# Performance work log

Measured on AMD Instinct MI355X. Metric: run time of the kernel, lower is better.

## Reference

```python
import math
import jax
import jax.numpy as jnp
from jax import lax
import numpy as np

D_MODEL = 2048
BATCH = 8
SEQ = 4096
DEPTH = 4

HEAD_DIM = 128
REL_HEADS = 8
A_HEADS = REL_HEADS
A_KV_HEADS = 2
A_WINDOW = 128
B_HEADS = 8
C_HEADS = REL_HEADS
C_KV_GROUPS = 2
CMP_BLOCK = 32
CMP_STRIDE = 16
CMP_HIDDEN = 256
SEL_BLOCK = 64
N_SELECT = 8
C_WINDOW = 512
D_HEADS = 8
D_CONV = 4
GDN_CHUNK = 64
NUM_BUCKETS = 32
MAX_DISTANCE = 128
D_FF = 11 * D_MODEL // 4
FFN_CONV = 3
Q_BLOCK = 128
EPS = 1e-6
NEG_INF = -1e30
FORCE_SCORE = 1e9
SCALE = HEAD_DIM ** -0.5
EVEN_WIDTH = (A_HEADS + B_HEADS) * HEAD_DIM
ODD_WIDTH = (C_HEADS + D_HEADS) * HEAD_DIM
EVEN_SPLITS = (A_HEADS * HEAD_DIM, A_KV_HEADS * HEAD_DIM, A_KV_HEADS * HEAD_DIM,
               B_HEADS * HEAD_DIM, B_HEADS * HEAD_DIM, B_HEADS * HEAD_DIM, B_HEADS)
ODD_SPLITS = ((C_HEADS * HEAD_DIM,) + (C_KV_GROUPS * HEAD_DIM,) * 6 + (3 * C_HEADS,)
              + (D_HEADS * HEAD_DIM,) * 3 + (D_HEADS, D_HEADS, D_HEADS * HEAD_DIM))
EVEN_COLS = sum(EVEN_SPLITS)
ODD_COLS = sum(ODD_SPLITS)


def rmsnorm(x, g):
    xf = x.astype(jnp.float32)
    y = xf * lax.rsqrt(jnp.mean(xf * xf, axis=-1, keepdims=True) + EPS)
    return (y * g.astype(jnp.float32)).astype(x.dtype)


def l2norm(x):
    return x * lax.rsqrt(jnp.sum(x * x, axis=-1, keepdims=True) + EPS)


def split_cols(x, sizes):
    cuts = [int(c) for c in np.cumsum(sizes)[:-1]]
    return jnp.split(x, cuts, axis=-1)


def causal_dwconv(x, w):
    width, t = w.shape[0], x.shape[1]
    xp = jnp.pad(x, ((0, 0), (width - 1, 0), (0, 0)))
    return sum(xp[:, j:j + t] * w[j] for j in range(width))


def masked_softmax(logits, mask):
    p = jax.nn.softmax(jnp.where(mask, logits, NEG_INF), axis=-1)
    return jnp.where(mask, p, 0.0)


def t5_bucket(dist):
    max_exact = NUM_BUCKETS // 2
    n = jnp.maximum(dist, 0)
    log_ratio = jnp.log(jnp.maximum(n, 1).astype(jnp.float32) / max_exact) / math.log(MAX_DISTANCE / max_exact)
    large = jnp.minimum(max_exact + (log_ratio * (NUM_BUCKETS - max_exact)).astype(jnp.int32), NUM_BUCKETS - 1)
    return jnp.where(n < max_exact, n, large)


def banded_blocks(x, window):
    bsz, t = x.shape[:2]
    nb, nprev = t // Q_BLOCK, window // Q_BLOCK
    xp = jnp.pad(x, ((0, 0), (window, 0), (0, 0), (0, 0))).reshape(bsz, nb + nprev, Q_BLOCK, *x.shape[2:])
    return jnp.concatenate([xp[:, s:s + nb] for s in range(nprev + 1)], axis=2)


def banded_mask_bias(rel_bias, window, nb):
    span = window + Q_BLOCK
    kl = jnp.arange(span)
    dist = jnp.arange(Q_BLOCK)[:, None] + window - kl[None, :]
    kpos = jnp.arange(nb)[:, None, None] * Q_BLOCK - window + kl
    mask = (dist >= 0) & (dist < window) & (kpos >= 0)
    bias = rel_bias[t5_bucket(dist)].transpose(2, 0, 1)
    return mask, bias


def swa_sink_attention(q, k, v, sinks, rel_bias):
    bsz, t, _ = q.shape
    nb = t // Q_BLOCK
    g, r = A_KV_HEADS, A_HEADS // A_KV_HEADS
    qb = q.reshape(bsz, nb, Q_BLOCK, g, r, HEAD_DIM)
    kb = banded_blocks(k.reshape(bsz, t, g, HEAD_DIM), A_WINDOW)
    vb = banded_blocks(v.reshape(bsz, t, g, HEAD_DIM), A_WINDOW)
    mask, bias = banded_mask_bias(rel_bias, A_WINDOW, nb)
    logits = (jnp.einsum('bnqgrd,bnkgd->bgrnqk', qb, kb).astype(jnp.float32) * SCALE
              + bias.reshape(g, r, 1, Q_BLOCK, -1).astype(jnp.float32))
    logits = jnp.where(mask, logits, NEG_INF)
    sink = sinks.astype(jnp.float32).reshape(g, r, 1, 1, 1)
    m = jnp.maximum(logits.max(axis=-1, keepdims=True), sink)
    e = jnp.where(mask, jnp.exp(logits - m), 0.0)
    p = e / (e.sum(axis=-1, keepdims=True) + jnp.exp(sink - m))
    o = jnp.einsum('bgrnqk,bnkgd->bnqgrd', p.astype(v.dtype), vb)
    return o.reshape(bsz, t, A_HEADS * HEAD_DIM)


def forgetting_attention(q, k, v, f_logit):
    bsz, t, _ = q.shape
    nb = t // Q_BLOCK
    heads = lambda a: a.reshape(bsz, t, B_HEADS, HEAD_DIM).transpose(0, 2, 1, 3)
    q, k, v = heads(q), heads(k), heads(v)
    c = jnp.cumsum(jax.nn.log_sigmoid(f_logit.astype(jnp.float32)), axis=1).transpose(0, 2, 1)
    qb = jnp.moveaxis(q.reshape(bsz, B_HEADS, nb, Q_BLOCK, HEAD_DIM), 2, 0)
    cb = jnp.moveaxis(c.reshape(bsz, B_HEADS, nb, Q_BLOCK), 2, 0)
    kpos = jnp.arange(t)

    def block(args):
        i, qi, ci = args
        qpos = i * Q_BLOCK + jnp.arange(Q_BLOCK)
        logits = (jnp.einsum('bhqd,bhkd->bhqk', qi, k).astype(jnp.float32) * SCALE
                  + ci[..., None] - c[:, :, None, :])
        p = masked_softmax(logits, kpos[None, :] <= qpos[:, None])
        return jnp.einsum('bhqk,bhkd->bhqd', p.astype(v.dtype), v)

    o = lax.map(block, (jnp.arange(nb), qb, cb))
    return o.transpose(1, 0, 3, 2, 4).reshape(bsz, t, B_HEADS * HEAD_DIM)


def compress_tokens(x, pe, w1, w2):
    bsz, t, g, d = x.shape
    ratio = CMP_BLOCK // CMP_STRIDE
    n_cmp = t // CMP_STRIDE - ratio + 1
    chunks = x.reshape(bsz, t // CMP_STRIDE, CMP_STRIDE, g, d)
    blocks = jnp.concatenate([chunks[:, m:m + n_cmp] for m in range(ratio)], axis=2) + pe[:, None, :]
    flat = blocks.transpose(0, 1, 3, 2, 4).reshape(bsz, n_cmp, g, CMP_BLOCK * d)
    return jax.nn.gelu(flat @ w1) @ w2


def nsa_attention(q, k_cmp, v_cmp, k_sel, v_sel, k_win, v_win, gate_logits, cmp_pos, cmp_w1, cmp_w2, rel_bias):
    bsz, t, _ = q.shape
    g, r = C_KV_GROUPS, C_HEADS // C_KV_GROUPS
    nb = t // Q_BLOCK
    kv = lambda a: a.reshape(bsz, t, g, HEAD_DIM)
    kc = compress_tokens(kv(k_cmp), cmp_pos[0], cmp_w1[0], cmp_w2[0])
    vc = compress_tokens(kv(v_cmp), cmp_pos[1], cmp_w1[1], cmp_w2[1])
    cmp_end = jnp.arange(kc.shape[1]) * CMP_STRIDE + CMP_BLOCK - 1
    n_sb = t // SEL_BLOCK
    n_sel = min(N_SELECT, n_sb)
    ks = kv(k_sel).reshape(bsz, n_sb, SEL_BLOCK, g, HEAD_DIM).transpose(0, 3, 1, 2, 4)
    vs = kv(v_sel).reshape(bsz, n_sb, SEL_BLOCK, g, HEAD_DIM).transpose(0, 3, 1, 2, 4)
    kw = banded_blocks(kv(k_win), C_WINDOW)
    vw = banded_blocks(kv(v_win), C_WINDOW)
    mask_w, bias_w = banded_mask_bias(rel_bias, C_WINDOW, nb)
    bias_w = bias_w.reshape(g, r, Q_BLOCK, -1).astype(jnp.float32)
    tab = rel_bias.T.reshape(g, r, NUM_BUCKETS).astype(jnp.float32)
    gates = jax.nn.sigmoid(gate_logits.astype(jnp.float32)).reshape(bsz, nb, Q_BLOCK, 3, g, r)
    qb = q.reshape(bsz, nb, Q_BLOCK, g, r, HEAD_DIM)
    b_ar = jnp.arange(bsz)[:, None, None, None]
    g_ar = jnp.arange(g)[None, :, None, None]
    ratio = CMP_BLOCK // CMP_STRIDE
    n_chunk = t // CMP_STRIDE
    sel_ids = jnp.arange(n_sb)

    def block(args):
        i, qi, kwi, vwi, mwi, gi = args
        qpos = i * Q_BLOCK + jnp.arange(Q_BLOCK)
        lc = jnp.einsum('bqgrd,bcgd->bgrqc', qi, kc).astype(jnp.float32) * SCALE
        pc = masked_softmax(lc, cmp_end[None, :] <= qpos[:, None])
        o_cmp = jnp.einsum('bgrqc,bcgd->bqgrd', pc.astype(vc.dtype), vc)
        imp = jnp.pad(pc.sum(axis=2), ((0, 0), (0, 0), (0, 0), (ratio - 1, ratio - 1)))
        chunk = sum(imp[..., m:m + n_chunk] for m in range(ratio))
        blk = chunk.reshape(bsz, g, Q_BLOCK, n_sb, SEL_BLOCK // CMP_STRIDE).sum(-1)
        cur = (qpos // SEL_BLOCK)[:, None]
        forced = (sel_ids == 0) | (sel_ids == cur) | (sel_ids == cur - 1)
        score = jnp.where(forced, FORCE_SCORE, jnp.where(sel_ids > cur, -FORCE_SCORE, blk))
        _, idx = lax.top_k(score, n_sel)
        k_g = ks[b_ar, g_ar, idx].reshape(bsz, g, Q_BLOCK, n_sel * SEL_BLOCK, HEAD_DIM)
        v_g = vs[b_ar, g_ar, idx].reshape(bsz, g, Q_BLOCK, n_sel * SEL_BLOCK, HEAD_DIM)
        kpos = (idx[..., None] * SEL_BLOCK + jnp.arange(SEL_BLOCK)).reshape(bsz, g, Q_BLOCK, -1)
        dist = qpos[:, None] - kpos
        bias_s = jnp.moveaxis(tab[g_ar, :, t5_bucket(dist)], -1, 2)
        ls = jnp.einsum('bqgrd,bgqkd->bgrqk', qi, k_g).astype(jnp.float32) * SCALE + bias_s
        ps = masked_softmax(ls, (dist >= 0)[:, :, None])
        o_sel = jnp.einsum('bgrqk,bgqkd->bqgrd', ps.astype(v_g.dtype), v_g)
        lw = jnp.einsum('bqgrd,bkgd->bgrqk', qi, kwi).astype(jnp.float32) * SCALE + bias_w
        pw = masked_softmax(lw, mwi)
        o_win = jnp.einsum('bgrqk,bkgd->bqgrd', pw.astype(vwi.dtype), vwi)
        out = (gi[:, :, 0, :, :, None] * o_cmp + gi[:, :, 1, :, :, None] * o_sel
               + gi[:, :, 2, :, :, None] * o_win)
        return out.astype(q.dtype)

    mv = lambda a: jnp.moveaxis(a, 1, 0)
    o = lax.map(block, (jnp.arange(nb), mv(qb), mv(kw), mv(vw), mask_w, mv(gates)))
    return jnp.moveaxis(o, 0, 1).reshape(bsz, t, C_HEADS * HEAD_DIM)


def gated_deltanet(q, k, v, beta_logit, a, z, conv_w, a_log, dt_bias, norm_g):
    dtype = q.dtype
    bsz, t, _ = q.shape
    h, d, c = D_HEADS, HEAD_DIM, GDN_CHUNK
    n = t // c
    f32 = jnp.float32
    qkv = jax.nn.silu(causal_dwconv(jnp.concatenate([q, k, v], axis=-1), conv_w)).astype(f32)
    q, k, v = jnp.split(qkv, 3, axis=-1)
    chunked = lambda x: x.reshape(bsz, n, c, h, d).transpose(0, 3, 1, 2, 4)
    q = l2norm(chunked(q)) * SCALE
    k = l2norm(chunked(k))
    v = chunked(v)
    beta = jax.nn.sigmoid(beta_logit.astype(f32)).reshape(bsz, n, c, h).transpose(0, 3, 1, 2)
    g = -jnp.exp(a_log.astype(f32)) * jax.nn.softplus(a.astype(f32) + dt_bias.astype(f32))
    gam = jnp.cumsum(g.reshape(bsz, n, c, h).transpose(0, 3, 1, 2), axis=-1)
    causal = jnp.tril(jnp.ones((c, c), bool))
    strict = jnp.tril(jnp.ones((c, c), bool), -1)
    diff = gam[..., :, None] - gam[..., None, :]
    decay = jnp.where(causal, jnp.exp(jnp.where(causal, diff, 0.0)), 0.0)
    k_beta = k * beta[..., None]
    m = jnp.eye(c, dtype=f32) + jnp.where(strict, jnp.einsum('bhnid,bhnjd->bhnij', k_beta, k) * decay, 0.0)
    u = lax.linalg.triangular_solve(m, v * beta[..., None], left_side=True, lower=True, unit_diagonal=True)
    w = lax.linalg.triangular_solve(m, k_beta * jnp.exp(gam)[..., None], left_side=True, lower=True, unit_diagonal=True)

    def step(state, inp):
        qc, kc, uc, wc, dc, gc = inp
# ... rest of the reference not shown
```

## Files before the change

kernel.hip:

```cpp
#define MIXERS 3
#define N_LAUNCH_MODE 1
#include <hip/hip_runtime.h>
#include <cstdio>
#include <cstdint>

#define LAS __attribute__((address_space(3)))
typedef unsigned short bf16_t;
typedef short bf16x8 __attribute__((ext_vector_type(8)));
typedef short s16x4 __attribute__((ext_vector_type(4)));
typedef float f32x2 __attribute__((ext_vector_type(2)));
typedef float f32x4 __attribute__((ext_vector_type(4)));
typedef float f32x16 __attribute__((ext_vector_type(16)));
typedef unsigned u32x2 __attribute__((ext_vector_type(2)));
typedef unsigned u32x4 __attribute__((ext_vector_type(4)));

constexpr int NB = 8, T = 4096, M = NB * T, D = 2048, HD = 128;
constexpr int EV_N = 4616, EV_NP = 4864, OD_N = 6696, OD_NP = 6912, FF = 5632, FF2 = 11264;
constexpr int MH = M / 2;
constexpr int NTHR = 512, NWAVE = 8;
constexpr int LDS_BYTES = 159744;
constexpr int LDS_BARW = LDS_BYTES - 16;
constexpr float EPS = 1e-6f;
constexpr float SCALE = 0.08838834764831845f;
constexpr float INV_SCALE = 11.313708498984761f;
// ... 854 lines not shown
                float sk = bflo(k.x) * bflo(k.x) + bfhi(k.x) * bfhi(k.x) + bflo(k.y) * bflo(k.y) + bfhi(k.y) * bfhi(k.y) + bflo(k.z) * bflo(k.z) + bfhi(k.z) * bfhi(k.z) + bflo(k.w) * bflo(k.w) + bfhi(k.w) * bfhi(k.w);
                sq = row16_sum(sq); sk = row16_sum(sk);
                mq = fmaxf(mq, sq); mk = fmaxf(mk, sk); }
        }
#pragma unroll
        for (int o = 16; o < 64; o <<= 1) { mq = fmaxf(mq, shx(mq, o)); mk = fmaxf(mk, shx(mk, o)); }
        if ((tid & 63) == 0) { atomicMax(nrm + bh * 2, __float_as_uint(mq)); atomicMax(nrm + bh * 2 + 1, __float_as_uint(mk)); }
    }
}
__device__ __forceinline__ void fscan_phase(const Frame& F, const bf16_t* __restrict__ proj, const float* __restrict__ bforget, float* __restrict__ cf) {
    LAS float* red = (LAS float*)F.lds;
    const int tid = TID;
    for (int it = F.bid; it < NB * 8; it += F.G) {
        const int b = it >> 3, h = it & 7; const float bf = bforget[h];
        float v[8]; float s = 0.f;
#pragma unroll
        for (int i = 0; i < 8; ++i) { const int t = tid * 8 + i; const float x = bf2f(proj[(size_t)(b * T + t) * EV_NP + EC_F + h]) + bf;
            const float ls = fminf(x, 0.f) - log1pf(__expf(-fabsf(x))); s += ls; v[i] = s; }
        __syncthreads();
        red[tid] = s;
        __syncthreads();
        if (tid < 64) { float a = 0.f;
            float loc[8];
#pragma unroll
            for (int i = 0; i < 8; ++i) { a += red[tid * 8 + i]; loc[i] = a; }
            float incl = a;
#pragma unroll
            for (int o = 1; o < 64; o <<= 1) { const float n = shu(incl, o); if (tid >= o) incl += n; }
            const float excl = incl - a;
#pragma unroll
            for (int i = 0; i < 8; ++i) red[tid * 8 + i] = excl + loc[i];
        }
        __syncthreads();
        const float base = tid > 0 ? red[tid - 1] : 0.f;
#pragma unroll
        for (int i = 0; i < 8; ++i) cf[(size_t)it * T + tid * 8 + i] = base + v[i];
    }
    __syncthreads();
}

__device__ __forceinline__ void even_attn_phase(const Frame& F, const bf16_t* __restrict__ proj, bf16_t* __restrict__ mix, const float* __restrict__ cf, const float* __restrict__ relb, const float* __restrict__ sinks, const unsigned* __restrict__ nrm, unsigned* __restrict__ qhead) {
    using namespace att;
    LAS unsigned char* lds = F.lds;
    const int tid = opaque_tid(), wid = __builtin_amdgcn_readfirstlane(tid >> 6), lane = tid & 63, r32 = lane & 31, hi = lane >> 5;
    LAS float* al_l = (LAS float*)(lds + EL_WS) + wid * 64;
    LAS float* cfr = (LAS float*)(lds + EL_CFR) + wid * 64;
    LAS float* tab = (LAS float*)(lds + EL_TAB);
    constexpr int LD = EV_NP;
    LAS int* qi = (LAS int*)(lds + EL_MISC);
    for (int i = tid; i < 1024; i += NTHR) tab[i] = relb[t5_bucket(i & 127) * 8 + (i >> 7)] * INV_SCALE;
    for (;;) {
        __syncthreads();
        if (threadIdx.x == 0) *qi = (int)__hip_atomic_fetch_add(qhead, 1u, __ATOMIC_RELAXED, __HIP_MEMORY_SCOPE_AGENT);
        __syncthreads();
        const int it = __builtin_amdgcn_readfirstlane(*qi);
        if (it >= 2048) break;
        const int tid = opaque_tid(), lane = tid & 63, r32 = lane & 31, hi = lane >> 5;
        const int vb0 = (int)(uintptr_t)(lds + L_V) + v_rd_base(lane);
        const KvOff ko = kv_dma_off(tid, LD);
        if (it < 1024) {
            const int qb = 15 - (it >> 6), bh = it & 63;
            const int b = bh >> 3, h = bh & 7, P0 = qb * 256, qpos0 = P0 + wid * 32;
            const bf16_t* Qg = proj + (size_t)(b * T + qpos0 + r32) * LD + EC_QB + h * 128;
            const bf16_t* Kg = proj + (size_t)(b * T) * LD + EC_KB + h * 128;
            const bf16_t* Vg = proj + (size_t)(b * T) * LD + EC_VB + h * 128;
            const float* cfh = cf + (size_t)(b * 8 + h) * T;
            bf16x8 qr[8];
#pragma unroll
            for (int d0 = 0; d0 < 8; ++d0) qr[d0] = *(const bf16x8*)(Qg + d0 * 16 + hi * 8);
            const float crefS = cfh[P0 + 255] * INV_SCALE;
            float m_reg = -1e30f, l_reg = 0.f; f32x16 o[4] = {};
            const int ntile = 4 * qb + 4;
            int jlo;
            { const float bnd = 2.f * sqrtf(__uint_as_float(nrm[(b * 8 + h) * 2]) * __uint_as_float(nrm[(b * 8 + h) * 2 + 1])) * SCALE * 1.02f + cfh[P0];
              const bool keep = (lane >= 4 * qb) || (bnd - cfh[lane * 64 + 63] >= -36.f);
              jlo = __builtin_amdgcn_readfirstlane(__builtin_ctzll(__ballot(keep))); }
            const int nT = ntile - jlo;
#define FOX_ISSUE(k_) do { const int t_ = jlo + (k_), s_ = (k_) & 3; kv_dma(lds + s_ * KVBUF, Kg + (size_t)(t_ * 64) * LD, Vg + (size_t)(t_ * 64) * LD, LD, ko, wid); \
                __builtin_amdgcn_global_load_lds((const unsigned*)(cfh + t_ * 64 + lane), (LAS unsigned*)(cfr + s_ * 512), 4, 0, 0); } while (0)
            __syncthreads();
            int kb = 0; const LAS float* kbb = cfr;
            pingpong_attn<5>(nT, wid, lds, vb0, qr, o, m_reg, l_reg, al_l, r32, hi,
                [&](int k) { FOX_ISSUE(k); },
                [&](int s) { kb = (jlo + s) * 64; kbb = cfr + (s & 3) * 512; return kb <= qpos0 + 31; },
                [&](int, f32x16& p0, f32x16& p1) {
#pragma unroll
                    for (int g4 = 0; g4 < 4; ++g4) { const f32x4 b0 = *(const LAS f32x4*)(kbb + 8 * g4 + 4 * hi), b1 = *(const LAS f32x4*)(kbb + 32 + 8 * g4 + 4 * hi);
#pragma unroll
                        for (int i = 0; i < 4; ++i) { p0[4 * g4 + i] += fmaf(b0[i], -INV_SCALE, crefS); p1[4 * g4 + i] += fmaf(b1[i], -INV_SCALE, crefS); } }
                    if (kb + 63 > qpos0) {
                        const int dq = qpos0 + r32 - kb - 4 * hi; const float NEG = -__builtin_inff();
#pragma unroll
                        for (int r = 0; r < 16; ++r) { const int c = (r & 3) + 8 * (r >> 2); if (dq - c < 0) p0[r] = NEG; if (dq - c - 32 < 0) p1[r] = NEG; }
                    }
                });
#undef FOX_ISSUE
            float rs[16]; lanes_to_rows(__builtin_amdgcn_rcpf(l_reg), rs, al_l, r32, hi);
            store_o_bf16(o, rs, mix + (size_t)(b * T + qpos0) * D + 1024 + h * 128, D, r32, hi);
        } else {
            const int i2 = it - 1024, qb = i2 & 63, bg = i2 >> 6, b = bg >> 1, g = bg & 1;
            const int hl = wid >> 1, head = g * 4 + hl, P0 = qb * 64, qpos0 = P0 + (wid & 1) * 32;
            const bf16_t* Qg = proj + (size_t)(b * T + qpos0 + r32) * LD + EC_QA + head * 128;
            const bf16_t* Kg = proj + (size_t)(b * T) * LD + EC_KA + g * 128;
            const bf16_t* Vg = proj + (size_t)(b * T) * LD + EC_VA + g * 128;
            bf16x8 qr[8];
#pragma unroll
            for (int d0 = 0; d0 < 8; ++d0) qr[d0] = *(const bf16x8*)(Qg + d0 * 16 + hi * 8);
            float m_reg = sinks[head] * INV_SCALE, l_reg = 1.f; f32x16 o[4] = {};
            const LAS float* tb = tab + head * 128;
            const int jt0 = (qb >= 2 ? qb - 2 : 0), nT = qb - jt0 + 1;
            __syncthreads();
            int kb = 0;
            pingpong_attn<4>(nT, wid, lds, vb0, qr, o, m_reg, l_reg, al_l, r32, hi,
                [&](int k) { kv_dma(lds + (k & 3) * KVBUF, Kg + (size_t)((jt0 + k) * 64) * LD, Vg + (size_t)((jt0 + k) * 64) * LD, LD, ko, wid); },
                [&](int s) { kb = (jt0 + s) * 64; return kb <= qpos0 + 31 && kb + 63 >= qpos0 - 127; },
                [&](int, f32x16& p0, f32x16& p1) {
                    const int dq = qpos0 + r32 - kb - 4 * hi; const float NEG = -__builtin_inff();
#pragma unroll
                    for (int r = 0; r < 16; ++r) { const int c = (r & 3) + 8 * (r >> 2); const int d0_ = dq - c, d1_ = dq - c - 32;
                        float t0 = tb[d0_ & 127], t1 = tb[d1_ & 127];
                        asm("" : "+v"(t0), "+v"(t1));
                        p0[r] = ((unsigned)d0_ < 128u) ? p0[r] + t0 : NEG; p1[r] = ((unsigned)d1_ < 128u) ? p1[r] + t1 : NEG; }
                });
            float rs[16]; lanes_to_rows(__builtin_amdgcn_rcpf(l_reg), rs, al_l, r32, hi);
            store_o_bf16(o, rs, mix + (size_t)(b * T + qpos0) * D + head * 128, D, r32, hi);
        }
    }
    __syncthreads();
}

#define N_EVEN_PHASES 5
#define even_mixer_phases \
    PH_BEGIN { pg8::Gemm g{RES, (const bf16_t*)(ws + WS_W_EV_IN + j * SZ_W_EV_IN), M, EC_F, D, D}; pg8::StaticOrder S; S.init(M, EC_F, F.G, F.bid);     \
               pg8::EpiStoreBf16 E{PROJ, EV_NP, RSTD}; pg8::gemm_phase(F.lds, g, S, E); } PH_END \
    PH_BEGIN fscan_phase(F, PROJ, F.in[I_EV_BF] + j * 8, (float*)(ws + WS_CF)); fox_norm_phase(F, PROJ, F.ctl + CW_NORM + j * 128); PH_END \
    PH_BEGIN even_attn_phase(F, PROJ, HB, (const float*)(ws + WS_CF), F.in[I_RELB], F.in[I_EV_SINK] + j * 8, F.ctl + CW_NORM + j * 128, F.ctl + CW_QUEUE + 64 * (4 + j)); PH_END \
    PH_BEGIN { pg8::Gemm g{HB, (const bf16_t*)(ws + WS_W_EV_OUT + j * SZ_W_OUT), M, D, D, D}; pg8::StaticOrder S; S.init(M, D, F.G, F.bid); \
               pg8::EpiAddRes E{RES, D}; pg8::gemm_phase(F.lds, g, S, E); } PH_END \
    PH_BEGIN rowstat_phase(F, RES, RSTD); PH_END
namespace gdn {
constexpr int RLD = 260, AMLD = 68;
constexpr int L_R = 0, L_KB16 = 64 * RLD * 4, L_QB16 = L_KB16 + 64 * 272, L_AM = L_QB16 + 64 * 272, L_GAM = L_AM + 64 * AMLD * 4, L_BETA = L_GAM + 256, L_BEG = L_BETA + 256, L_END = L_BEG + 256, L_WL = L_END + 16  , L_END2 = L_WL + 3 * 4 * 128 * 4;
static_assert(L_END2 <= LDS_BARW && (L_KB16 % 16) == 0 && (L_AM % 16) == 0 && (L_WL % 16) == 0, "gdn lds");
constexpr int RS16 = 272;

__device__ __forceinline__ void chunk_phase(const Frame& F, const bf16_t* __restrict__ proj, const float* __restrict__ convw, const float* __restrict__ alog, const float* __restrict__ dtb, unsigned* __restrict__ qhead) {
    LAS unsigned char* lds = F.lds;
    unsigned char* ws = F.ws;
    bf16_t* Ug = (bf16_t*)(ws + WS_G_U); bf16_t* Wg = (bf16_t*)(ws + WS_G_W); bf16_t* QGg = (bf16_t*)(ws + WS_G_QG); bf16_t* KTg = (bf16_t*)(ws + WS_G_KT);
    bf16_t* ATg = (bf16_t*)(ws + WS_G_ATT); float* GLg = (float*)(ws + WS_G_GL);
    LAS float* R = (LAS float*)(lds + L_R);
    LAS float* AM = (LAS float*)(lds + L_AM); LAS float* GAM = (LAS float*)(lds + L_GAM); LAS float* BETA = (LAS float*)(lds + L_BETA); LAS float* BEG = (LAS float*)(lds + L_BEG);
    LAS int* qi = (LAS int*)(lds + L_END);
    unsigned pend = 0u;
    if (threadIdx.x == 0) pend = __hip_atomic_fetch_add(qhead, 1u, __ATOMIC_RELAXED, __HIP_MEMORY_SCOPE_AGENT);
    for (;;) {
        __syncthreads();
        if (threadIdx.x == 0) { *qi = (int)pend; pend = __hip_atomic_fetch_add(qhead, 1u, __ATOMIC_RELAXED, __HIP_MEMORY_SCOPE_AGENT); }
        __syncthreads();
        const int ci = __builtin_amdgcn_readfirstlane(*qi);
        if (ci >= NCHUNK) break;
        const int n = ci & 63, bh = ci >> 6, b = bh >> 3, h = bh & 7, t0 = n * 64;
        const int tl = opaque_tid(), c0 = (tl & 15) * 8, i0 = tl >> 4;
        u32x4 xv[3][2][4];
#pragma unroll
        for (int which = 0; which < 3; ++which) {
            const int pcol = (which == 0 ? OC_QD : which == 1 ? OC_KD : OC_VD) + h * 128;
#pragma unroll
            for (int e = 0; e < 2; ++e)
#pragma unroll
                for (int jj = 0; jj < 4; ++jj) { const int t = t0 + i0 + e * 32 - 3 + jj, tc = t < 0 ? 0 : t;
                    xv[which][e][jj] = *(const u32x4*)(proj + (size_t)(b * T + tc) * OD_NP + pcol + c0); }
        }
        f32x4 wld = (f32x4){0.f, 0.f, 0.f, 0.f};
        if (tl < 384) { const int wh = tl >> 7, jj = (tl & 127) >> 5, c4 = tl & 31; wld = *(const f32x4*)(convw + (size_t)jj * 3072 + wh * 1024 + h * 128 + c4 * 4); }
        float bl = 0.f, al = 0.f;
        if (tl < 64) { const size_t row = (size_t)(b * T + t0 + tl) * OD_NP; bl = bf2f(proj[row + OC_BETA + h]); al = bf2f(proj[row + OC_A + h]); }
        LAS float* WL = (LAS float*)(lds + L_WL);
        if (tl < 384) *(LAS f32x4*)(WL + ((tl >> 7) * 4 + ((tl & 127) >> 5)) * 128 + (tl & 31) * 4) = wld;
        if (tl < 64) {
            const float x = al + dtb[h];
            const float sp = fmaxf(x, 0.f) + log1pf(__expf(-fabsf(x)));
            float g = -__expf(alog[h]) * sp;
#pragma unroll
            for (int o = 1; o < 64; o <<= 1) { const float nb = shu(g, o); if (tl >= o) g += nb; }
            const float be = sigmoidf_(bl); GAM[tl] = g; BETA[tl] = be; BEG[tl] = be * __expf(g);
            if (tl == 63) GLg[ci] = __expf(g);
        }
        __syncthreads();
#pragma unroll
        for (int which = 0; which < 3; ++which) {
            f32x4 wa[4], wb[4];
#pragma unroll
            for (int jj = 0; jj < 4; ++jj) { wa[jj] = *(LAS f32x4*)(WL + (which * 4 + jj) * 128 + c0); wb[jj] = *(LAS f32x4*)(WL + (which * 4 + jj) * 128 + c0 + 4); }
#pragma unroll
            for (int e = 0; e < 2; ++e) {
                const int i = i0 + e * 32;
                float acc[8];
#pragma unroll
                for (int q = 0; q < 8; ++q) acc[q] = 0.f;
#pragma unroll
                for (int jj = 0; jj < 4; ++jj) {
                    const float vz = (t0 + i - 3 + jj >= 0) ? 1.f : 0.f; const u32x4 x = xv[which][e][jj];
                    const f32x4 a_ = wa[jj] * vz, b_ = wb[jj] * vz;
                    acc[0] += a_[0] * bflo(x.x); acc[1] += a_[1] * bfhi(x.x); acc[2] += a_[2] * bflo(x.y); acc[3] += a_[3] * bfhi(x.y);
                    acc[4] += b_[0] * bflo(x.z); acc[5] += b_[1] * bfhi(x.z); acc[6] += b_[2] * bflo(x.w); acc[7] += b_[3] * bfhi(x.w);
                }
                float ss = 0.f;
#pragma unroll
                for (int q = 0; q < 8; ++q) { acc[q] = siluf_(acc[q]); ss += acc[q] * acc[q]; }
                if (which < 2) {
                    ss = row16_sum(ss);
                    const float rn = rsqrtf(ss + EPS) * (which == 0 ? SCALE : 1.f);
#pragma unroll
                    for (int q = 0; q < 8; ++q) acc[q] *= rn;
                    u32x4 w; w.x = cvt_pk_bf16(acc[0], acc[1]); w.y = cvt_pk_bf16(acc[2], acc[3]); w.z = cvt_pk_bf16(acc[4], acc[5]); w.w = cvt_pk_bf16(acc[6], acc[7]);
                    *(LAS u32x4*)(lds + (which == 0 ? L_QB16 : L_KB16) + i * RS16 + c0 * 2) = w;
                }
                if (which >= 1) { const float sc = (which == 1) ? BEG[i] : BETA[i]; LAS float* dst = R + i * RLD + (which == 1 ? 128 : 0) + c0;
                    *(LAS f32x4*)dst = (f32x4){acc[0], acc[1], acc[2], acc[3]} * sc; *(LAS f32x4*)(dst + 4) = (f32x4){acc[4], acc[5], acc[6], acc[7]} * sc; }
            }
        }
        __syncthreads();
        {
            const int t2 = opaque_tid(), wid = __builtin_amdgcn_readfirstlane(t2 >> 6), lane = t2 & 63, r32 = lane & 31, hi = lane >> 5;
            const int mat = wid >> 2, ti = (wid >> 1) & 1, tj = wid & 1;
            f32x16 acc = {};
            if (!(ti == 0 && tj == 1)) {
                LAS unsigned char* xa = lds + (mat == 0 ? L_KB16 : L_QB16) + (32 * ti + r32) * RS16 + hi * 16;
                LAS unsigned char* xb = lds + L_KB16 + (32 * tj + r32) * RS16 + hi * 16;
#pragma unroll
                for (int ks = 0; ks < 8; ++ks) acc = __builtin_amdgcn_mfma_f32_32x32x16_bf16(*(LAS bf16x8*)(xa + ks * 32), *(LAS bf16x8*)(xb + ks * 32), acc, 0, 0, 0);
            }
            const int jc = 32 * tj + r32; const float gj = GAM[jc];
#pragma unroll
            for (int r = 0; r < 16; ++r) {
                const int i = 32 * ti + att::crow(r, hi);
                const float dec = __expf(fminf(GAM[i] - gj, 0.f));
                if (mat == 0) AM[i * AMLD + jc] = (jc < i) ? acc[r] * BETA[i] * dec : 0.f;
                else ATg[(size_t)ci * 4096 + i * 64 + jc] = f2bf((jc <= i) ? acc[r] * dec : 0.f);
            }
        }
        __syncthreads();
        const int tid3 = opaque_tid();
        {
            { const int i = tid3 >> 3, c0 = (tid3 & 7) * 16; const float eg = __expf(GAM[i]);
#pragma unroll
              for (int q8 = 0; q8 < 2; ++q8) { const u32x4 x = *(LAS u32x4*)(lds + L_QB16 + i * RS16 + (c0 + q8 * 8) * 2);
                  u32x4 w; w.x = cvt_pk_bf16(bflo(x.x) * eg, bfhi(x.x) * eg); w.y = cvt_pk_bf16(bflo(x.y) * eg, bfhi(x.y) * eg);
                  w.z = cvt_pk_bf16(bflo(x.z) * eg, bfhi(x.z) * eg); w.w = cvt_pk_bf16(bflo(x.w) * eg, bfhi(x.w) * eg);
                  *(u32x4*)(QGg + (size_t)ci * 8192 + i * 128 + c0 + q8 * 8) = w; } }
            { const int dk = tid3 >> 2, i0 = (tid3 & 3) * 16; const float gl = GAM[63];
#pragma unroll
              for (int q8 = 0; q8 < 2; ++q8) { float v[8];
#pragma unroll
                  for (int e = 0; e < 8; ++e) { const int i = i0 + q8 * 8 + e; v[e] = bf2f(*(LAS bf16_t*)(lds + L_KB16 + i * RS16 + dk * 2)) * __expf(gl - GAM[i]); }
                  u32x4 w; w.x = cvt_pk_bf16(v[0], v[1]); w.y = cvt_pk_bf16(v[2], v[3]); w.z = cvt_pk_bf16(v[4], v[5]); w.w = cvt_pk_bf16(v[6], v[7]);
                  *(u32x4*)(KTg + (size_t)ci * 8192 + dk * 64 + i0 + q8 * 8) = w; } }
        }
        {
            const int l3 = tid3 & 63, ln = l3 & 15, lk = l3 >> 4, w3 = __builtin_amdgcn_readfirstlane(tid3 >> 6);
            LAS float* Ro = R; LAS float* AMo = AM;
            asm volatile("" : "+v"(Ro), "+v"(AMo));
#pragma unroll
            for (int bb = 0; bb < 4; ++bb) {
                if (bb > 0) {
                    const int col0 = w3 * 32 + ln, col1 = col0 + 16;
                    f32x4 c0v, c1v;
#pragma unroll
                    for (int r = 0; r < 4; ++r) { c0v[r] = Ro[(16 * bb + 4 * lk + r) * RLD + col0]; c1v[r] = Ro[(16 * bb + 4 * lk + r) * RLD + col1]; }
#pragma unroll
                    for (int bp = 0; bp < bb; ++bp)
#pragma unroll
                        for (int s = 0; s < 4; ++s) {
                            const float am = -AMo[(16 * bb + ln) * AMLD + 16 * bp + 4 * s + lk];
                            const float x0 = Ro[(16 * bp + 4 * s + lk) * RLD + col0], x1 = Ro[(16 * bp + 4 * s + lk) * RLD + col1];
                            c0v = __builtin_amdgcn_mfma_f32_16x16x4f32(am, x0, c0v, 0, 0, 0);
                            c1v = __builtin_amdgcn_mfma_f32_16x16x4f32(am, x1, c1v, 0, 0, 0);
                        }
#pragma unroll
                    for (int r = 0; r < 4; ++r) { Ro[(16 * bb + 4 * lk + r) * RLD + col0] = c0v[r]; Ro[(16 * bb + 4 * lk + r) * RLD + col1] = c1v[r]; }
                    __syncthreads();
                }
                if (tid3 < 256) {
                    LAS float* rc = Ro + (16 * bb) * RLD + tid3;
                    float x[16];
#pragma unroll
                    for (int i = 0; i < 16; ++i) x[i] = rc[i * RLD];
#pragma unroll
                    for (int i = 1; i < 16; ++i) {
#pragma unroll
                        for (int j4 = 0; j4 < (i + 3) / 4; ++j4) {
                            const f32x4 am = *(LAS f32x4*)(AMo + (16 * bb + i) * AMLD + 16 * bb + j4 * 4);
#pragma unroll
                            for (int e = 0; e < 4; ++e) if (j4 * 4 + e < i) x[i] -= am[e] * x[j4 * 4 + e];
                        }
                    }
#pragma unroll
                    for (int i = 1; i < 16; ++i) rc[i * RLD] = x[i];
                }
                __syncthreads();
            }
        }
        {
            const int tid4 = opaque_tid();
#pragma unroll
            for (int e = 0; e < 4; ++e) { const int idx = tid4 + e * NTHR, i = idx >> 5, ch = idx & 31;
                const f32x4 a0 = *(LAS f32x4*)(R + i * RLD + ch * 8), a1 = *(LAS f32x4*)(R + i * RLD + ch * 8 + 4);
                const float sg = ch < 16 ? 1.f : -1.f;
                u32x4 w; w.x = cvt_pk_bf16(a0[0] * sg, a0[1] * sg); w.y = cvt_pk_bf16(a0[2] * sg, a0[3] * sg); w.z = cvt_pk_bf16(a1[0] * sg, a1[1] * sg); w.w = cvt_pk_bf16(a1[2] * sg, a1[3] * sg);
                *(u32x4*)((ch < 16 ? Ug : Wg) + (size_t)ci * 8192 + i * 128 + (ch & 15) * 8) = w; }
        }
    }
    __syncthreads();
}

__device__ __forceinline__ bf16x8 ld_afrag(const bf16_t* __restrict__ rowp, int hi) {
    const u32x2 a = *(const u32x2*)(rowp + 4 * hi), b = *(const u32x2*)(rowp + 8 + 4 * hi);
    u32x4 w = {a.x, a.y, b.x, b.y}; return *reinterpret_cast<bf16x8*>(&w);
}
__device__ __forceinline__ bf16x8 acc_bfrag(const f32x16& x, int s) {
    u32x4 w = {cvt_pk_bf16(x[8 * s + 0], x[8 * s + 1]), cvt_pk_bf16(x[8 * s + 2], x[8 * s + 3]), cvt_pk_bf16(x[8 * s + 4], x[8 * s + 5]), cvt_pk_bf16(x[8 * s + 6], x[8 * s + 7])};
    return *reinterpret_cast<bf16x8*>(&w);
}

constexpr int SL_W = 0, SL_QG = SL_W + 64 * 272, SL_KT = SL_QG + 64 * 272, SL_AT = SL_KT + 128 * 144, SL_U = SL_AT + 64 * 144, SL_OS = SL_U + 64 * 256, SL_END = SL_OS + 64 * 132 * 4;
static_assert(SL_END <= LDS_BARW, "scan lds");
__device__ __forceinline__ bf16x8 ld_afrag_lds(const LAS unsigned char* rowp, int hi) {
    const u32x2 a = *(const LAS u32x2*)(rowp + 8 * hi), b = *(const LAS u32x2*)(rowp + 16 + 8 * hi);
    u32x4 w = {a.x, a.y, b.x, b.y}; return *reinterpret_cast<bf16x8*>(&w);
}
__device__ __forceinline__ void scan_item(const Frame& F, int bh, const bf16_t* __restrict__ proj, bf16_t* __restrict__ mix, const float* __restrict__ gnorm) {
    LAS unsigned char* lds = F.lds;
    const int tid = opaque_tid(), wid = __builtin_amdgcn_readfirstlane(tid >> 6), lane = tid & 63, r32 = lane & 31, hi = lane >> 5;
    unsigned char* ws = F.ws;
    const bf16_t* Ug = (const bf16_t*)(ws + WS_G_U); const bf16_t* Wg = (const bf16_t*)(ws + WS_G_W); const bf16_t* QGg = (const bf16_t*)(ws + WS_G_QG); const bf16_t* KTg = (const bf16_t*)(ws + WS_G_KT);
    const bf16_t* ATg = (const bf16_t*)(ws + WS_G_ATT); const float* GLg = (const float*)(ws + WS_G_GL);
    LAS float* OS = (LAS float*)(lds + SL_OS);
    const int b = bh >> 3, h = bh & 7;
    const bool loader = wid >= 4;
    u32x4 st[18];
#define SCAN_LOAD(ci_) do { const size_t c_ = (size_t)(ci_); const int lt = opaque_tid() & 255;     \
        _Pragma("unroll") for (int e = 0; e < 4; ++e) { const int idx = lt + 256 * e; \
            st[e]      = *(const u32x4*)(Wg  + c_ * 8192 + (idx >> 4) * 128 + (idx & 15) * 8); \
            st[4 + e]  = *(const u32x4*)(QGg + c_ * 8192 + (idx >> 4) * 128 + (idx & 15) * 8); \
            st[8 + e]  = *(const u32x4*)(KTg + c_ * 8192 + (idx >> 3) * 64 + (idx & 7) * 8); \
            st[12 + e] = *(const u32x4*)(Ug  + c_ * 8192 + (idx >> 4) * 128 + (idx & 15) * 8); } \
        _Pragma("unroll") for (int e = 0; e < 2; ++e) { const int idx = lt + 256 * e; st[16 + e] = *(const u32x4*)(ATg + c_ * 4096 + (idx >> 3) * 64 + (idx & 7) * 8); } } while (0)
#define SCAN_STORE() do { const int lt = opaque_tid() & 255; \
        _Pragma("unroll") for (int e = 0; e < 4; ++e) { const int idx = lt + 256 * e; \
            *(LAS u32x4*)(lds + SL_W  + (idx >> 4) * 272 + (idx & 15) * 16) = st[e]; \
            *(LAS u32x4*)(lds + SL_QG + (idx >> 4) * 272 + (idx & 15) * 16) = st[4 + e]; \
            *(LAS u32x4*)(lds + SL_KT + (idx >> 3) * 144 + (idx & 7) * 16) = st[8 + e]; \
            *(LAS u32x4*)(lds + SL_U  + (idx >> 4) * 256 + (idx & 15) * 16) = st[12 + e]; } \
        _Pragma("unroll") for (int e = 0; e < 2; ++e) { const int idx = lt + 256 * e; *(LAS u32x4*)(lds + SL_AT + (idx >> 3) * 144 + (idx & 7) * 16) = st[16 + e]; } } while (0)
    const int ci0 = bh * 64;
    const int ni = tid >> 3, nc0 = (tid & 7) * 16;
    const bf16_t* zbase = proj + (size_t)(b * T + ni) * OD_NP + OC_Z + h * 128 + nc0;
    u32x4 z0 = *(const u32x4*)zbase, z1 = *(const u32x4*)(zbase + 8);
    float glv = GLg[ci0];
    if (loader) SCAN_LOAD(ci0);
    __syncthreads();
    if (loader) { SCAN_STORE(); SCAN_LOAD(ci0 + 1); }
    __syncthreads();
    f32x16 S[4] = {};
#pragma unroll 1
    for (int n = 0; n < 64; ++n) {
        if (!loader) {
            const int c0 = 32 * wid;
            bf16x8 vb[2][2];
#pragma unroll
            for (int mt = 0; mt < 2; ++mt) {
                f32x16 vn;
#pragma unroll
                for (int r = 0; r < 16; ++r) vn[r] = bf2f(*(const LAS bf16_t*)(lds + SL_U + (32 * mt + att::crow(r, hi)) * 256 + (c0 + r32) * 2));
                const LAS unsigned char* wrow = lds + SL_W + (32 * mt + r32) * 272;
#pragma unroll
                for (int kt = 0; kt < 4; ++kt)
#pragma unroll
                    for (int s = 0; s < 2; ++s) vn = __builtin_amdgcn_mfma_f32_32x32x16_bf16(ld_afrag_lds(wrow + (kt * 32 + s * 16) * 2, hi), acc_bfrag(S[kt], s), vn, 0, 0, 0);
                vb[mt][0] = acc_bfrag(vn, 0); vb[mt][1] = acc_bfrag(vn, 1);
            }
#pragma unroll
            for (int mt = 0; mt < 2; ++mt) {
                f32x16 oa = {};
                const LAS unsigned char* qrow = lds + SL_QG + (32 * mt + r32) * 272;
#pragma unroll
                for (int kt = 0; kt < 4; ++kt)
#pragma unroll
                    for (int s = 0; s < 2; ++s) oa = __builtin_amdgcn_mfma_f32_32x32x16_bf16(ld_afrag_lds(qrow + (kt * 32 + s * 16) * 2, hi), acc_bfrag(S[kt], s), oa, 0, 0, 0);
                const LAS unsigned char* arow = lds + SL_AT + (32 * mt + r32) * 144;
#pragma unroll
                for (int m2 = 0; m2 <= mt; ++m2)
#pragma unroll
                    for (int s = 0; s < 2; ++s) oa = __builtin_amdgcn_mfma_f32_32x32x16_bf16(ld_afrag_lds(arow + (m2 * 32 + s * 16) * 2, hi), vb[m2][s], oa, 0, 0, 0);
#pragma unroll
                for (int r = 0; r < 16; ++r) OS[(32 * mt + att::crow(r, hi)) * 132 + c0 + r32] = oa[r];
            }
#pragma unroll
            for (int kt = 0; kt < 4; ++kt) {
#pragma unroll
                for (int r = 0; r < 16; ++r) S[kt][r] *= glv;
                const LAS unsigned char* krow = lds + SL_KT + (32 * kt + r32) * 144;
#pragma unroll
                for (int m2 = 0; m2 < 2; ++m2)
#pragma unroll
                    for (int s = 0; s < 2; ++s) S[kt] = __builtin_amdgcn_mfma_f32_32x32x16_bf16(ld_afrag_lds(krow + (m2 * 32 + s * 16) * 2, hi), vb[m2][s], S[kt], 0, 0, 0);
            }
        }
        __syncthreads();
        {
            const int t = n * 64 + ni;
            float v[16]; float ss = 0.f;
#pragma unroll
            for (int q = 0; q < 4; ++q) { const f32x4 x = *(LAS f32x4*)(OS + ni * 132 + nc0 + q * 4); v[q * 4] = x[0]; v[q * 4 + 1] = x[1]; v[q * 4 + 2] = x[2]; v[q * 4 + 3] = x[3]; }
#pragma unroll
            for (int q = 0; q < 16; ++q) ss += v[q] * v[q];
            ss += shx(ss, 1); ss += shx(ss, 2); ss += shx(ss, 4);
            const float rn = rsqrtf(ss * (1.f / 128.f) + EPS);
            const float z[16] = {bflo(z0.x), bfhi(z0.x), bflo(z0.y), bfhi(z0.y), bflo(z0.z), bfhi(z0.z), bflo(z0.w), bfhi(z0.w),
                                 bflo(z1.x), bfhi(z1.x), bflo(z1.y), bfhi(z1.y), bflo(z1.z), bfhi(z1.z), bflo(z1.w), bfhi(z1.w)};
            float y[16];
#pragma unroll
            for (int q = 0; q < 16; ++q) y[q] = v[q] * rn * gnorm[nc0 + q] * siluf_(z[q]);
            u32x4 w0, w1;
            w0.x = cvt_pk_bf16(y[0], y[1]); w0.y = cvt_pk_bf16(y[2], y[3]); w0.z = cvt_pk_bf16(y[4], y[5]); w0.w = cvt_pk_bf16(y[6], y[7]);
            w1.x = cvt_pk_bf16(y[8], y[9]); w1.y = cvt_pk_bf16(y[10], y[11]); w1.z = cvt_pk_bf16(y[12], y[13]); w1.w = cvt_pk_bf16(y[14], y[15]);
            bf16_t* mrow = mix + (size_t)(b * T + t) * D + 1024 + h * 128 + nc0;
            *(u32x4*)mrow = w0; *(u32x4*)(mrow + 8) = w1;
            if (n + 1 < 64) { const bf16_t* zn = zbase + (size_t)((n + 1) * 64) * OD_NP; z0 = *(const u32x4*)zn; z1 = *(const u32x4*)(zn + 8); glv = GLg[ci0 + n + 1]; }
        }
        if (loader && n + 1 < 64) { SCAN_STORE(); if (n + 2 < 64) SCAN_LOAD(ci0 + n + 2); }
        __syncthreads();
    }
#undef SCAN_LOAD
#undef SCAN_STORE
}
}
namespace pg8 {
struct EpiProjOdd {
    static constexpr bool PERM = true;
    bf16_t* O; int ldc; bf16_t* kcmp; bf16_t* vcmp; const float* rs;
    __device__ __forceinline__ void prefetch(const Unit& u, int ui) const { rs_prefetch(rs, u.pm, ui); }
    __device__ __forceinline__ void operator()(const f32x4 (&acc)[2][2][4][2], const Unit& u, int wr, int wc, int ui, int) const {
        const int ol_ = opaque_tid() & 63, fr = ol_ & 15, fq = ol_ >> 4;
        const int row0 = u.pm * BM + wr * 64 + fr, col0 = u.pn * BM + wc * 32 + 8 * fq;
        const bool cmp = (u.pn == 8 || u.pn == 9);
        bf16_t* cb = (u.pn == 8) ? kcmp : vcmp;
        float r_[2][4];
        rs_read(r_, ui, wr, fr);
#pragma unroll
        for (int ai = 0; ai < 2; ++ai)
#pragma unroll
            for (int m = 0; m < 4; ++m) { const int row = row0 + ai * HALF + m * 16; const float r = r_[ai][m];
#pragma unroll
                for (int bj = 0; bj < 2; ++bj) { const f32x4 v0 = acc[ai][bj][m][0] * r, v1 = acc[ai][bj][m][1] * r;
                    u32x4 w; w.x = cvt_pk_bf16(v0[0], v0[1]); w.y = cvt_pk_bf16(v0[2], v0[3]); w.z = cvt_pk_bf16(v1[0], v1[1]); w.w = cvt_pk_bf16(v1[2], v1[3]);
                    bf16_t* p = cmp ? cb + ((size_t)((row / T) * 2 + bj) * T + (row % T)) * 128 + wc * 32 + 8 * fq
                                    : O + (size_t)row * ldc + col0 + bj * HALF;
                    *(u32x4*)p = w; } }
    }
};
__device__ __forceinline__ float gelu_tanh(float x) { const float y = 0.7978845608028654f * (x + 0.044715f * x * x * x); return x * __builtin_amdgcn_rcpf(1.f + __expf(-2.f * y)); }
struct EpiGeluBf16 {
    static constexpr bool PERM = true;
    bf16_t* O; int ldc; const float* bias;
// ... 371 lines not shown
```

Baseline: 14.28 ms.

## Software-pipeline GDN chunk loop by prefetching next chunk's inputs

The GDN chunk phase is restructured so the global loads (conv inputs, conv weights, beta/a values) for the next queued chunk are issued before the current chunk's MFMA and triangular-solve work. The next chunk's conv/normalize step runs after the current chunk's write-out. Work-queue indices are fetched one chunk ahead to support this. The goal is to hide global-memory latency behind compute. The cost is about 100 extra VGPRs held live across the whole chunk body, which may reduce occupancy or cause spills.

New measurement: 14.26 ms, median of 2. No clear change (-0.1%).

```diff
diff --git a/kernel.hip b/kernel.hip
--- a/kernel.hip
+++ b/kernel.hip
@@ -1030,76 +1030,76 @@
     LAS float* R = (LAS float*)(lds + L_R);
     LAS float* AM = (LAS float*)(lds + L_AM); LAS float* GAM = (LAS float*)(lds + L_GAM); LAS float* BETA = (LAS float*)(lds + L_BETA); LAS float* BEG = (LAS float*)(lds + L_BEG);
     LAS int* qi = (LAS int*)(lds + L_END);
+    u32x4 xv[3][2][4]; f32x4 wld = (f32x4){0.f, 0.f, 0.f, 0.f}; unsigned blr = 0u, alr = 0u;
+#define CH_LOADS(ci_) do { const int n_ = (ci_) & 63, bh_ = (ci_) >> 6, b_ = bh_ >> 3, h_ = bh_ & 7, t0_ = n_ * 64; \
+        const int tl_ = opaque_tid(), c0_ = (tl_ & 15) * 8, i0_ = tl_ >> 4;     \
+        _Pragma("unroll") for (int which = 0; which < 3; ++which) {             \
+            const int pcol = (which == 0 ? OC_QD : which == 1 ? OC_KD : OC_VD) + h_ * 128; \
+            _Pragma("unroll") for (int e = 0; e < 2; ++e) \
+                _Pragma("unroll") for (int jj = 0; jj < 4; ++jj) { const int t = t0_ + i0_ + e * 32 - 3 + jj, tc = t < 0 ? 0 : t;         \
+                    xv[which][e][jj] = *(const u32x4*)(proj + (size_t)(b_ * T + tc) * OD_NP + pcol + c0_); } } \
+        if (tl_ < 384) { const int wh = tl_ >> 7, jj = (tl_ & 127) >> 5, c4 = tl_ & 31; wld = *(const f32x4*)(convw + (size_t)jj * 3072 + wh * 1024 + h_ * 128 + c4 * 4); } \
+        if (tl_ < 64) { const size_t row = (size_t)(b_ * T + t0_ + tl_) * OD_NP; blr = proj[row + OC_BETA + h_]; alr = proj[row + OC_A + h_]; } } while (0)
+#define CH_STEP01(ci_) do { const int n = (ci_) & 63, bh = (ci_) >> 6, h = bh & 7, t0 = n * 64; const int tl = opaque_tid(), c0 = (tl & 15) * 8, i0 = tl >> 4; \
+        LAS float* WL = (LAS float*)(lds + L_WL); \
+        if (tl < 384) *(LAS f32x4*)(WL + ((tl >> 7) * 4 + ((tl & 127) >> 5)) * 128 + (tl & 31) * 4) = wld; \
+        if (tl < 64) { \
+            const float bl = __uint_as_float(blr << 16), al = __uint_as_float(alr << 16); const float x = al + dtb[h]; \
+            const float sp = fmaxf(x, 0.f) + log1pf(__expf(-fabsf(x))); \
+            float g = -__expf(alog[h]) * sp; \
+        _Pragma("unroll") \
+            for (int o = 1; o < 64; o <<= 1) { const float nb = shu(g, o); if (tl >= o) g += nb; } \
+            const float be = sigmoidf_(bl); GAM[tl] = g; BETA[tl] = be; BEG[tl] = be * __expf(g); \
+            if (tl == 63) GLg[ci_] = __expf(g); \
+        } \
+        __syncthreads(); \
+        _Pragma("unroll") \
+        for (int which = 0; which < 3; ++which) { \
+            f32x4 wa[4], wb[4]; \
+        _Pragma("unroll") \
+            for (int jj = 0; jj < 4; ++jj) { wa[jj] = *(LAS f32x4*)(WL + (which * 4 + jj) * 128 + c0); wb[jj] = *(LAS f32x4*)(WL + (which * 4 + jj) * 128 + c0 + 4); } \
+        _Pragma("unroll") \
+            for (int e = 0; e < 2; ++e) { \
+                const int i = i0 + e * 32; \
+                float acc[8]; \
+        _Pragma("unroll") \
+                for (int q = 0; q < 8; ++q) acc[q] = 0.f; \
+        _Pragma("unroll") \
+                for (int jj = 0; jj < 4; ++jj) { \
+                    const float vz = (t0 + i - 3 + jj >= 0) ? 1.f : 0.f; const u32x4 x = xv[which][e][jj]; \
+                    const f32x4 a_ = wa[jj] * vz, b_ = wb[jj] * vz; \
+                    acc[0] += a_[0] * bflo(x.x); acc[1] += a_[1] * bfhi(x.x); acc[2] += a_[2] * bflo(x.y); acc[3] += a_[3] * bfhi(x.y); \
+                    acc[4] += b_[0] * bflo(x.z); acc[5] += b_[1] * bfhi(x.z); acc[6] += b_[2] * bflo(x.w); acc[7] += b_[3] * bfhi(x.w); \
+                } \
+                float ss = 0.f; \
+        _Pragma("unroll") \
+                for (int q = 0; q < 8; ++q) { acc[q] = siluf_(acc[q]); ss += acc[q] * acc[q]; } \
+                if (which < 2) { \
+                    ss = row16_sum(ss); \
+                    const float rn = rsqrtf(ss + EPS) * (which == 0 ? SCALE : 1.f); \
+        _Pragma("unroll") \
+                    for (int q = 0; q < 8; ++q) acc[q] *= rn; \
+                    u32x4 w; w.x = cvt_pk_bf16(acc[0], acc[1]); w.y = cvt_pk_bf16(acc[2], acc[3]); w.z = cvt_pk_bf16(acc[4], acc[5]); w.w = cvt_pk_bf16(acc[6], acc[7]); \
+                    *(LAS u32x4*)(lds + (which == 0 ? L_QB16 : L_KB16) + i * RS16 + c0 * 2) = w; \
+                } \
+                if (which >= 1) { const float sc = (which == 1) ? BEG[i] : BETA[i]; LAS float* dst = R + i * RLD + (which == 1 ? 128 : 0) + c0; \
+                    *(LAS f32x4*)dst = (f32x4){acc[0], acc[1], acc[2], acc[3]} * sc; *(LAS f32x4*)(dst + 4) = (f32x4){acc[4], acc[5], acc[6], acc[7]} * sc; } \
+            } \
+        } \
+    } while (0)
     unsigned pend = 0u;
     if (threadIdx.x == 0) pend = __hip_atomic_fetch_add(qhead, 1u, __ATOMIC_RELAXED, __HIP_MEMORY_SCOPE_AGENT);
+    __syncthreads();
+    if (threadIdx.x == 0) { *qi = (int)pend; pend = __hip_atomic_fetch_add(qhead, 1u, __ATOMIC_RELAXED, __HIP_MEMORY_SCOPE_AGENT); }
+    __syncthreads();
+    int ci = __builtin_amdgcn_readfirstlane(*qi);
+    if (ci < NCHUNK) { CH_LOADS(ci); CH_STEP01(ci); }
+    if (threadIdx.x == 0) { *qi = (int)pend; pend = __hip_atomic_fetch_add(qhead, 1u, __ATOMIC_RELAXED, __HIP_MEMORY_SCOPE_AGENT); }
     for (;;) {
+        if (ci >= NCHUNK) break;
         __syncthreads();
-        if (threadIdx.x == 0) { *qi = (int)pend; pend = __hip_atomic_fetch_add(qhead, 1u, __ATOMIC_RELAXED, __HIP_MEMORY_SCOPE_AGENT); }
-        __syncthreads();
-        const int ci = __builtin_amdgcn_readfirstlane(*qi);
-        if (ci >= NCHUNK) break;
-        const int n = ci & 63, bh = ci >> 6, b = bh >> 3, h = bh & 7, t0 = n * 64;
-        const int tl = opaque_tid(), c0 = (tl & 15) * 8, i0 = tl >> 4;
-        u32x4 xv[3][2][4];
-#pragma unroll
-        for (int which = 0; which < 3; ++which) {
-            const int pcol = (which == 0 ? OC_QD : which == 1 ? OC_KD : OC_VD) + h * 128;
-#pragma unroll
-            for (int e = 0; e < 2; ++e)
-#pragma unroll
-                for (int jj = 0; jj < 4; ++jj) { const int t = t0 + i0 + e * 32 - 3 + jj, tc = t < 0 ? 0 : t;
-                    xv[which][e][jj] = *(const u32x4*)(proj + (size_t)(b * T + tc) * OD_NP + pcol + c0); }
-        }
-        f32x4 wld = (f32x4){0.f, 0.f, 0.f, 0.f};
-        if (tl < 384) { const int wh = tl >> 7, jj = (tl & 127) >> 5, c4 = tl & 31; wld = *(const f32x4*)(convw + (size_t)jj * 3072 + wh * 1024 + h * 128 + c4 * 4); }
-        float bl = 0.f, al = 0.f;
-        if (tl < 64) { const size_t row = (size_t)(b * T + t0 + tl) * OD_NP; bl = bf2f(proj[row + OC_BETA + h]); al = bf2f(proj[row + OC_A + h]); }
-        LAS float* WL = (LAS float*)(lds + L_WL);
-        if (tl < 384) *(LAS f32x4*)(WL + ((tl >> 7) * 4 + ((tl & 127) >> 5)) * 128 + (tl & 31) * 4) = wld;
-        if (tl < 64) {
-            const float x = al + dtb[h];
-            const float sp = fmaxf(x, 0.f) + log1pf(__expf(-fabsf(x)));
-            float g = -__expf(alog[h]) * sp;
-#pragma unroll
-            for (int o = 1; o < 64; o <<= 1) { const float nb = shu(g, o); if (tl >= o) g += nb; }
-            const float be = sigmoidf_(bl); GAM[tl] = g; BETA[tl] = be; BEG[tl] = be * __expf(g);
-            if (tl == 63) GLg[ci] = __expf(g);
-        }
-        __syncthreads();
-#pragma unroll
-        for (int which = 0; which < 3; ++which) {
-            f32x4 wa[4], wb[4];
-#pragma unroll
-            for (int jj = 0; jj < 4; ++jj) { wa[jj] = *(LAS f32x4*)(WL + (which * 4 + jj) * 128 + c0); wb[jj] = *(LAS f32x4*)(WL + (which * 4 + jj) * 128 + c0 + 4); }
-#pragma unroll
-            for (int e = 0; e < 2; ++e) {
-                const int i = i0 + e * 32;
-                float acc[8];
-#pragma unroll
-                for (int q = 0; q < 8; ++q) acc[q] = 0.f;
-#pragma unroll
-                for (int jj = 0; jj < 4; ++jj) {
-                    const float vz = (t0 + i - 3 + jj >= 0) ? 1.f : 0.f; const u32x4 x = xv[which][e][jj];
-                    const f32x4 a_ = wa[jj] * vz, b_ = wb[jj] * vz;
-                    acc[0] += a_[0] * bflo(x.x); acc[1] += a_[1] * bfhi(x.x); acc[2] += a_[2] * bflo(x.y); acc[3] += a_[3] * bfhi(x.y);
-                    acc[4] += b_[0] * bflo(x.z); acc[5] += b_[1] * bfhi(x.z); acc[6] += b_[2] * bflo(x.w); acc[7] += b_[3] * bfhi(x.w);
-                }
-                float ss = 0.f;
-#pragma unroll
-                for (int q = 0; q < 8; ++q) { acc[q] = siluf_(acc[q]); ss += acc[q] * acc[q]; }
-                if (which < 2) {
-                    ss = row16_sum(ss);
-                    const float rn = rsqrtf(ss + EPS) * (which == 0 ? SCALE : 1.f);
-#pragma unroll
-                    for (int q = 0; q < 8; ++q) acc[q] *= rn;
-                    u32x4 w; w.x = cvt_pk_bf16(acc[0], acc[1]); w.y = cvt_pk_bf16(acc[2], acc[3]); w.z = cvt_pk_bf16(acc[4], acc[5]); w.w = cvt_pk_bf16(acc[6], acc[7]);
-                    *(LAS u32x4*)(lds + (which == 0 ? L_QB16 : L_KB16) + i * RS16 + c0 * 2) = w;
-                }
-                if (which >= 1) { const float sc = (which == 1) ? BEG[i] : BETA[i]; LAS float* dst = R + i * RLD + (which == 1 ? 128 : 0) + c0;
-                    *(LAS f32x4*)dst = (f32x4){acc[0], acc[1], acc[2], acc[3]} * sc; *(LAS f32x4*)(dst + 4) = (f32x4){acc[4], acc[5], acc[6], acc[7]} * sc; }
-            }
-        }
-        __syncthreads();
+        const int ci_next = __builtin_amdgcn_readfirstlane(*qi);
+        if (ci_next < NCHUNK) CH_LOADS(ci_next);
         {
             const int t2 = opaque_tid(), wid = __builtin_amdgcn_readfirstlane(t2 >> 6), lane = t2 & 63, r32 = lane & 31, hi = lane >> 5;
             const int mat = wid >> 2, ti = (wid >> 1) & 1, tj = wid & 1;
@@ -1180,6 +1180,7 @@
                 __syncthreads();
             }
         }
+        if (threadIdx.x == 0) { *qi = (int)pend; pend = __hip_atomic_fetch_add(qhead, 1u, __ATOMIC_RELAXED, __HIP_MEMORY_SCOPE_AGENT); }
         {
             const int tid4 = opaque_tid();
 #pragma unroll
@@ -1189,7 +1190,12 @@
                 u32x4 w; w.x = cvt_pk_bf16(a0[0] * sg, a0[1] * sg); w.y = cvt_pk_bf16(a0[2] * sg, a0[3] * sg); w.z = cvt_pk_bf16(a1[0] * sg, a1[1] * sg); w.w = cvt_pk_bf16(a1[2] * sg, a1[3] * sg);
                 *(u32x4*)((ch < 16 ? Ug : Wg) + (size_t)ci * 8192 + i * 128 + (ch & 15) * 8) = w; }
         }
-    }
+        __syncthreads();
+        if (ci_next < NCHUNK) CH_STEP01(ci_next);
+        ci = ci_next;
+    }
+#undef CH_STEP01
+#undef CH_LOADS
     __syncthreads();
 }
 
```
